# Optimization experiments

Measured on AMD Instinct MI355X. Metric: run time of the kernel, lower is better.

Reference implementation:

```python
import jax
import jax.numpy as jnp
from jax import lax

D_MODEL = 1024
BATCH = 32
SEQ = 2048
DEPTH = 1

HEAD_DIM = 64
FOX_HEADS = D_MODEL // (2 * HEAD_DIM)
NSA_HEADS = D_MODEL // (2 * HEAD_DIM)
NSA_KV_HEADS = max(1, NSA_HEADS // 4)
MIX_WIDTH = (FOX_HEADS + NSA_HEADS) * HEAD_DIM
CMP_LEN = 32
CMP_STRIDE = 16
CMP_HIDDEN = 2 * HEAD_DIM
SEL_BLOCK = 64
SEL_TOPK = 16
WINDOW = 512
Q_BLOCK = 128
SEL_CHUNK = 16
N_BRANCH = 3
MEM_LEN = 256
CROSS_HEADS = 4
CROSS_HEAD_DIM = D_MODEL // CROSS_HEADS
MLP_HIDDEN = 4 * D_MODEL
ROPE_THETA = 10000.0
RMS_EPS = 1e-6
NEG_BIG = -1e30
FORCE_SCORE = 1e4

FOX_QKV = FOX_HEADS * HEAD_DIM
NSA_Q = NSA_HEADS * HEAD_DIM
NSA_KV = NSA_KV_HEADS * HEAD_DIM
IN_SPLITS = (FOX_QKV, FOX_QKV, FOX_QKV, FOX_HEADS, NSA_Q, NSA_KV, NSA_KV, NSA_KV, NSA_KV, NSA_KV, NSA_KV, NSA_HEADS * N_BRANCH)
IN_COLS = sum(IN_SPLITS)


def _rms_norm(x, g):
    xf = x.astype(jnp.float32)
    y = xf * lax.rsqrt(jnp.mean(xf * xf, axis=-1, keepdims=True) + RMS_EPS)
    return (y * g.astype(jnp.float32)).astype(x.dtype)


def _rope(x, pos):
    half = x.shape[-1] // 2
    inv = ROPE_THETA ** (-jnp.arange(half, dtype=jnp.float32) / half)
    ang = pos.astype(jnp.float32)[:, None] * inv[None, :]
    cos, sin = jnp.cos(ang), jnp.sin(ang)
    xf = x.astype(jnp.float32)
    x1, x2 = xf[..., :half], xf[..., half:]
    return jnp.concatenate([x1 * cos - x2 * sin, x2 * cos + x1 * sin], axis=-1).astype(x.dtype)


def _split_cols(a, sizes):
    out, lo = [], 0
    for s in sizes:
        out.append(a[..., lo:lo + s])
        lo += s
    return out


def _fox_attention(q, k, v, log_f):
    T = q.shape[2]
    scale = q.shape[-1] ** -0.5
    c = jnp.cumsum(log_f, axis=-1)
    outs = []
    for i in range(T // Q_BLOCK):
        lo, hi = i * Q_BLOCK, (i + 1) * Q_BLOCK
        s = jnp.einsum('bhqd,bhkd->bhqk', q[:, :, lo:hi], k[:, :, :hi]).astype(jnp.float32) * scale
        s = s + c[:, :, lo:hi, None] - c[:, :, None, :hi]
        causal = jnp.arange(lo, hi)[:, None] >= jnp.arange(hi)[None, :]
        s = jnp.where(causal, s, -jnp.inf)
        p = jax.nn.softmax(s, axis=-1).astype(v.dtype)
        outs.append(jnp.einsum('bhqk,bhkd->bhqd', p, v[:, :, :hi]))
    return jnp.concatenate(outs, axis=2)


def _nsa_attention(q, k_cmp, v_cmp, k_slc, v_slc, k_win, v_win, gate_logits,
                   w_ck1, w_ck2, w_cv1, w_cv2, pe_k, pe_v):
    B, T, H, dh = q.shape
    G = k_cmp.shape[1]
    R = H // G
    scale = dh ** -0.5
    pos = jnp.arange(T)
    qg = q.reshape(B, T, G, R, dh).transpose(0, 2, 3, 1, 4)

    n_cmp = (T - CMP_LEN) // CMP_STRIDE + 1
    starts = jnp.arange(n_cmp) * CMP_STRIDE
    blk_idx = starts[:, None] + jnp.arange(CMP_LEN)[None, :]

    def compress(a, pe, w1, w2):
        blk = a[:, :, blk_idx] + pe
        flat = blk.reshape(B, G, n_cmp, CMP_LEN * dh)
        return jax.nn.silu(flat @ w1) @ w2

    kc = compress(k_cmp, pe_k, w_ck1, w_ck2)
    vc = compress(v_cmp, pe_v, w_cv1, w_cv2)
    s_c = jnp.einsum('bgrtd,bgnd->bgrtn', qg, kc).astype(jnp.float32) * scale
    valid_c = (starts + CMP_LEN - 1)[None, :] <= pos[:, None]
    s_c = jnp.where(valid_c, s_c, NEG_BIG)
    p_c = jax.nn.softmax(s_c, axis=-1) * jnp.any(valid_c, axis=-1)[:, None].astype(jnp.float32)
    o_cmp = jnp.einsum('bgrtn,bgnd->bgrtd', p_c.astype(vc.dtype), vc)

    n_sel = T // SEL_BLOCK
    sel_lo = jnp.arange(n_sel) * SEL_BLOCK
    overlap = ((starts[:, None] < sel_lo[None, :] + SEL_BLOCK)
               & (starts[:, None] + CMP_LEN > sel_lo[None, :])).astype(jnp.float32)
    imp = jnp.einsum('bgrtn,nj->bgtj', p_c, overlap)
    cur = pos // SEL_BLOCK
    jb = jnp.arange(n_sel)
    is_cur = jb[None, :] == cur[:, None]
    is_fixed = (jb[None, :] == 0) | (jb[None, :] == cur[:, None] - 1)
    imp = jnp.where(is_cur, 2.0 * FORCE_SCORE, jnp.where(is_fixed, FORCE_SCORE, imp))
    imp = jnp.where(jb[None, :] <= cur[:, None], imp, -1.0)
    n_top = min(SEL_TOPK, n_sel)
    _, top_idx = lax.top_k(imp, n_top)

    q_rot = _rope(qg, pos)
    ks_blk = _rope(k_slc, pos).reshape(B, G, n_sel, SEL_BLOCK, dh)
    vs_blk = v_slc.reshape(B, G, n_sel, SEL_BLOCK, dh)
    n_ch = T // SEL_CHUNK
    q_ch = q_rot.reshape(B, G, R, n_ch, SEL_CHUNK, dh).transpose(3, 0, 1, 2, 4, 5)
    i_ch = top_idx.reshape(B, G, n_ch, SEL_CHUNK, n_top).transpose(2, 0, 1, 3, 4)
    t_ch = pos.reshape(n_ch, SEL_CHUNK)
    bi = jnp.arange(B)[:, None, None, None]
    gi = jnp.arange(G)[None, :, None, None]
    n_keys = n_top * SEL_BLOCK

    def sel_step(args):
        qc, ic, tc = args
        kg = ks_blk[bi, gi, ic].reshape(B, G, SEL_CHUNK, n_keys, dh)
        vg = vs_blk[bi, gi, ic].reshape(B, G, SEL_CHUNK, n_keys, dh)
        kpos = (ic[..., None] * SEL_BLOCK + jnp.arange(SEL_BLOCK)).reshape(B, G, SEL_CHUNK, n_keys)
        mask = kpos <= tc[:, None]
        s = jnp.einsum('bgrcd,bgckd->bgrck', qc, kg).astype(jnp.float32) * scale
        s = jnp.where(mask[:, :, None], s, -jnp.inf)
        p = jax.nn.softmax(s, axis=-1).astype(vg.dtype)
        return jnp.einsum('bgrck,bgckd->bgrcd', p, vg)

    o_slc = lax.map(sel_step, (q_ch, i_ch, t_ch))
    o_slc = o_slc.transpose(1, 2, 3, 0, 4, 5).reshape(B, G, R, T, dh)

    pad = ((0, 0), (0, 0), (WINDOW, 0), (0, 0))
    kw = jnp.pad(_rope(k_win, pos), pad)
    vw = jnp.pad(v_win, pad)
    n_qb = T // Q_BLOCK
    q_blk = q_rot.reshape(B, G, R, n_qb, Q_BLOCK, dh).transpose(3, 0, 1, 2, 4, 5)

    def win_step(args):
        qb, i = args
        lo = i * Q_BLOCK
        kb = lax.dynamic_slice_in_dim(kw, lo, Q_BLOCK + WINDOW, axis=2)
        vb = lax.dynamic_slice_in_dim(vw, lo, Q_BLOCK + WINDOW, axis=2)
        qpos = lo + jnp.arange(Q_BLOCK)
        kpos = lo - WINDOW + jnp.arange(Q_BLOCK + WINDOW)
        mask = ((kpos[None, :] <= qpos[:, None]) & (kpos[None, :] > qpos[:, None] - WINDOW)
                & (kpos[None, :] >= 0))
        s = jnp.einsum('bgrqd,bgkd->bgrqk', qb, kb).astype(jnp.float32) * scale
        s = jnp.where(mask, s, -jnp.inf)
        p = jax.nn.softmax(s, axis=-1).astype(vb.dtype)
        return jnp.einsum('bgrqk,bgkd->bgrqd', p, vb)

    o_win = lax.map(win_step, (q_blk, jnp.arange(n_qb)))
    o_win = o_win.transpose(1, 2, 3, 0, 4, 5).reshape(B, G, R, T, dh)

    gts = jax.nn.sigmoid(gate_logits.astype(jnp.float32)).astype(q.dtype)
    gts = gts.reshape(B, T, G, R, N_BRANCH).transpose(0, 2, 3, 1, 4)[..., None]
    o = gts[..., 0, :] * o_cmp + gts[..., 1, :] * o_slc + gts[..., 2, :] * o_win
    return o.transpose(0, 3, 1, 2, 4).reshape(B, T, H * dh)


def _hybrid_mixer(n, w_in, b_forget, w_ck1, w_ck2, w_cv1, w_cv2, pe_k, pe_v, w_out):
    B, T, _ = n.shape
    proj = n @ w_in
    fq, fk, fv, ff, nq, kc, vc, ks, vs, kw, vw, ng = _split_cols(proj, IN_SPLITS)

    def heads(a, h):
        return a.reshape(B, T, h, HEAD_DIM).transpose(0, 2, 1, 3)

    log_f = jax.nn.log_sigmoid((ff + b_forget).astype(jnp.float32)).transpose(0, 2, 1)
    o_fox = _fox_attention(heads(fq, FOX_HEADS), heads(fk, FOX_HEADS), heads(fv, FOX_HEADS), log_f)
    o_fox = o_fox.transpose(0, 2, 1, 3).reshape(B, T, FOX_QKV)
    o_nsa = _nsa_attention(nq.reshape(B, T, NSA_HEADS, HEAD_DIM),
                           heads(kc, NSA_KV_HEADS), heads(vc, NSA_KV_HEADS),
                           heads(ks, NSA_KV_HEADS), heads(vs, NSA_KV_HEADS),
                           heads(kw, NSA_KV_HEADS), heads(vw, NSA_KV_HEADS),
                           ng.reshape(B, T, NSA_HEADS, N_BRANCH),
                           w_ck1, w_ck2, w_cv1, w_cv2, pe_k, pe_v)
    return jnp.concatenate([o_fox, o_nsa], axis=-1) @ w_out


def _memory_cross_attention(n, m, w_q, w_kv, w_o):
    B, T, D = n.shape
    M = m.shape[1]
    q = (n @ w_q).reshape(B, T, CROSS_HEADS, CROSS_HEAD_DIM)
    kv = (m @ w_kv).reshape(B, M, 2, CROSS_HEADS, CROSS_HEAD_DIM)
    k, v = kv[:, :, 0], kv[:, :, 1]
    s = jnp.einsum('bthd,bmhd->bhtm', q, k).astype(jnp.float32) * (CROSS_HEAD_DIM ** -0.5)
    p = jax.nn.softmax(s, axis=-1).astype(v.dtype)
    o = jnp.einsum('bhtm,bmhd->bthd', p, v).reshape(B, T, D)
    return o @ w_o


def _sq_relu_mlp(n, w_up, w_down):
    return jnp.square(jax.nn.relu(n @ w_up)) @ w_down


def setup_inputs(seed: int = 0) -> dict:
    key = jax.random.key(seed)
    ks = jax.random.split(key, 23)
    f32 = jnp.float32
    L = DEPTH

    def dense(k, shape, fan_in):
        return jax.random.normal(k, shape, f32) * fan_in ** -0.5

    def gain(k, dim):
        return 1.0 + 0.05 * jax.random.normal(k, (L, dim), f32)

    return {
        'x': jax.random.normal(ks[0], (BATCH, SEQ, D_MODEL), f32),
        'mem': jax.random.normal(ks[1], (BATCH, MEM_LEN, D_MODEL), f32),
        'g_mix_pre': gain(ks[2], D_MODEL),
        'w_in': dense(ks[3], (L, D_MODEL, IN_COLS), D_MODEL),
        'b_forget': jax.random.uniform(ks[4], (L, FOX_HEADS), f32, 1.0, 5.0),
        'w_ck1': dense(ks[5], (L, CMP_LEN * HEAD_DIM, CMP_HIDDEN), CMP_LEN * HEAD_DIM),
        'w_ck2': dense(ks[6], (L, CMP_HIDDEN, HEAD_DIM), CMP_HIDDEN),
        'w_cv1': dense(ks[7], (L, CMP_LEN * HEAD_DIM, CMP_HIDDEN), CMP_LEN * HEAD_DIM),
        'w_cv2': dense(ks[8], (L, CMP_HIDDEN, HEAD_DIM), CMP_HIDDEN),
        'pe_k': 0.1 * jax.random.normal(ks[9], (L, CMP_LEN, HEAD_DIM), f32),
        'pe_v': 0.1 * jax.random.normal(ks[10], (L, CMP_LEN, HEAD_DIM), f32),
        'w_mix_out': dense(ks[11], (L, MIX_WIDTH, D_MODEL), MIX_WIDTH),
        'g_mix_post': gain(ks[12], D_MODEL),
        'g_x_pre': gain(ks[13], D_MODEL),
        'g_mem': gain(ks[14], D_MODEL),
        'w_xq': dense(ks[15], (L, D_MODEL, D_MODEL), D_MODEL),
        'w_xkv': dense(ks[16], (L, D_MODEL, 2 * D_MODEL), D_MODEL),
        'w_xo': dense(ks[17], (L, D_MODEL, D_MODEL), D_MODEL),
        'g_x_post': gain(ks[18], D_MODEL),
        'g_mlp_pre': gain(ks[19], D_MODEL),
        'w_up': dense(ks[20], (L, D_MODEL, MLP_HIDDEN), D_MODEL),
        'w_down': dense(ks[21], (L, MLP_HIDDEN, D_MODEL), MLP_HIDDEN),
        'g_mlp_post': gain(ks[22], D_MODEL),
    }


def reference(x, mem, g_mix_pre, w_in, b_forget, w_ck1, w_ck2, w_cv1, w_cv2, pe_k, pe_v,
              w_mix_out, g_mix_post, g_x_pre, g_mem, w_xq, w_xkv, w_xo, g_x_post,
              g_mlp_pre, w_up, w_down, g_mlp_post):
    h = x
    for l in range(DEPTH):
        n = _rms_norm(h, g_mix_pre[l])
        mix = _hybrid_mixer(n, w_in[l], b_forget[l], w_ck1[l], w_ck2[l], w_cv1[l], w_cv2[l],
# ... rest of the reference not shown
```

## Files before the change

kernel.hip:

```cpp
#include <hip/hip_runtime.h>
#include <hip/hip_cooperative_groups.h>
#include <cstdio>
#include <cstdint>
namespace cg = cooperative_groups;

#ifndef MK_ONE_LAUNCH
#define MK_ONE_LAUNCH 1
#endif

#define LAS __attribute__((address_space(3)))
typedef unsigned short bf16_t;
typedef short bf16x8 __attribute__((ext_vector_type(8)));
typedef short s16x4 __attribute__((ext_vector_type(4)));
typedef float f32x2 __attribute__((ext_vector_type(2)));
typedef float f32x4 __attribute__((ext_vector_type(4)));
typedef float f32x16 __attribute__((ext_vector_type(16)));
typedef unsigned u32x2 __attribute__((ext_vector_type(2)));
typedef unsigned u32x4 __attribute__((ext_vector_type(4)));

constexpr int BATCH = 32, SEQ = 2048, DM = 1024, MTOK = BATCH * SEQ;
constexpr int NPROJ = 3072;
constexpr int MEMLEN = 256, MMEM = BATCH * MEMLEN;
constexpr int FF = 4096;
constexpr float RMS_EPS = 1e-6f;
constexpr int C_FQ = 0, C_FK = 512, C_FV = 1024, C_NQ = 1536, C_KC = 2048, C_VC = 2176, C_KS = 2304, C_VS = 2432, C_KW = 2560, C_VW = 2688, C_FF = 2816, C_NG = 2824;

constexpr size_t MiB = 1u << 20;
constexpr size_t WS_CTL = 0;
constexpr size_t WS_WIN = 2 * MiB;
constexpr size_t WS_WOUT = 8 * MiB;
constexpr size_t WS_WXQ = 10 * MiB;
constexpr size_t WS_WXKV = 12 * MiB;
constexpr size_t WS_WXO = 16 * MiB;
constexpr size_t WS_WUP = 18 * MiB;
constexpr size_t WS_WDN = 26 * MiB;
constexpr size_t WS_WC1 = 34 * MiB;
constexpr size_t WS_ROPE = 36 * MiB;
constexpr size_t WS_BIAS1 = 37 * MiB;
constexpr size_t WS_FG = 40 * MiB;
constexpr size_t WS_C2 = 48 * MiB;
constexpr size_t WS_Y = 50 * MiB;
constexpr size_t WS_KC = 82 * MiB;
constexpr size_t WS_MN = 84 * MiB;
constexpr size_t WS_KX = 100 * MiB;
constexpr size_t WS_VT = 116 * MiB;
constexpr size_t WS_N = 132 * MiB;
constexpr size_t WS_G = 260 * MiB;
constexpr size_t WS_AO = 388 * MiB;
constexpr size_t WS_PROJ = 516 * MiB;
constexpr size_t WS_QX = 516 * MiB;
constexpr size_t WS_S = 644 * MiB;
constexpr size_t WS_U = 388 * MiB;
constexpr size_t WS_END = 900 * MiB;

constexpr int CW_QUEUE = 64;
constexpr int CW_XCNT = 16384;
constexpr int CW_NORM = 8192;

__device__ __forceinline__ unsigned pk2(float lo, float hi) {
    typedef __bf16 b2 __attribute__((ext_vector_type(2)));
    f32x2 v = {lo, hi}; b2 b = __builtin_convertvector(v, b2); return __builtin_bit_cast(unsigned, b);
}
__device__ __forceinline__ float bf_lo(unsigned u) { return __uint_as_float(u << 16); }
__device__ __forceinline__ float bf_hi(unsigned u) { return __uint_as_float(u & 0xffff0000u); }
__device__ __forceinline__ float wave_sum(float v) {
#pragma unroll
    for (int o = 1; o < 64; o <<= 1) v += __shfl_xor(v, o);
    return v;
}
__device__ __forceinline__ float wave_max(float v) {
#pragma unroll
    for (int o = 1; o < 64; o <<= 1) v = fmaxf(v, __shfl_xor(v, o));
    return v;
}

namespace pg8 {
constexpr int BM = 256, BK = 64, HALF = 128, HTB = HALF * BK * 2, STAGE_BYTES = 8 * HTB, NXCD = 8, WGM = 4;

__host__ __device__ __forceinline__ int lds_byte(int r, int c) { const int st = (r >> 4) * 2 + (c >> 5), rr = r & 15, cc = c & 31, ob = rr * 64 + cc * 2; return st * 1024 + (ob ^ (((ob >> 9) & 1) << 5)); }
__host__ __device__ __forceinline__ void stage_rc(int b, int& R, int& C) { const int st = b / 1024, sb = b % 1024, swz = sb ^ (((sb >> 9) & 1) << 5); R = (st >> 1) * 16 + swz / 64; C = (st & 1) * 32 + (swz % 64) / 2; }
__host__ __device__ __forceinline__ int perm32(int rho) { const int n = rho >> 4, i = rho & 15; return 8 * (i >> 2) + 4 * n + (i & 3); }

struct Unit { int pm, pn, z; size_t aoff, boff, coff; };
struct Gemm { const char* A; const char* Bt; unsigned lda, ldb; unsigned kstepA, kstepB; int K; };

// ... 9 lines not shown
        return true;
    }
};

template <int ACT  > struct EpiBf16 {
    static constexpr bool PERM = true;
    bf16_t* O; size_t ldc; const float* rscale = nullptr;
    __device__ __forceinline__ void operator()(const f32x4 (&acc)[2][2][4][2], const Unit& u, int wr, int wc, int fr, int fq) const {
        bf16_t* base = O + u.coff + (size_t)(wr * 64 + fr) * ldc + wc * 32 + 8 * fq;
#pragma unroll
        for (int ai = 0; ai < 2; ++ai)
#pragma unroll
            for (int m = 0; m < 4; ++m) { bf16_t* rowp = base + (size_t)(ai * HALF + m * 16) * ldc;
                const float rs = rscale ? rscale[u.pm * BM + wr * 64 + fr + ai * HALF + m * 16] : 1.f;
#pragma unroll
                for (int bj = 0; bj < 2; ++bj) { f32x4 v0 = acc[ai][bj][m][0] * rs, v1 = acc[ai][bj][m][1] * rs;
                    if (ACT == 1) {
#pragma unroll
                        for (int i = 0; i < 4; ++i) { const float a = fmaxf(v0[i], 0.f), b = fmaxf(v1[i], 0.f); v0[i] = a * a; v1[i] = b * b; } }
                    u32x4 w; w.x = pk2(v0[0], v0[1]); w.y = pk2(v0[2], v0[3]); w.z = pk2(v1[0], v1[1]); w.w = pk2(v1[2], v1[3]);
                    *(u32x4*)(rowp + bj * HALF) = w; } }
    }
};
struct EpiProj {
    static constexpr bool PERM = true;
    bf16_t* O; float* FG;
    __device__ __forceinline__ void operator()(const f32x4 (&acc)[2][2][4][2], const Unit& u, int wr, int wc, int fr, int fq) const {
        if (u.pn < 11) {
            bf16_t* base = O + u.coff + (size_t)(wr * 64 + fr) * NPROJ + wc * 32 + 8 * fq;
#pragma unroll
            for (int ai = 0; ai < 2; ++ai)
#pragma unroll
                for (int m = 0; m < 4; ++m) { bf16_t* rowp = base + (size_t)(ai * HALF + m * 16) * NPROJ;
#pragma unroll
                    for (int bj = 0; bj < 2; ++bj) { const f32x4 v0 = acc[ai][bj][m][0], v1 = acc[ai][bj][m][1];
                        u32x4 w; w.x = pk2(v0[0], v0[1]); w.y = pk2(v0[2], v0[3]); w.z = pk2(v1[0], v1[1]); w.w = pk2(v1[2], v1[3]);
                        *(u32x4*)(rowp + bj * HALF) = w; } }
        } else if (wc == 0) {
            float* base = FG + (size_t)(u.pm * BM + wr * 64 + fr) * 32 + 8 * fq;
#pragma unroll
            for (int ai = 0; ai < 2; ++ai)
#pragma unroll
                for (int m = 0; m < 4; ++m) { float* rowp = base + (size_t)(ai * HALF + m * 16) * 32;
                    *(f32x4*)(rowp) = acc[ai][0][m][0]; *(f32x4*)(rowp + 4) = acc[ai][0][m][1]; }
        }
    }
// ... 43 lines not shown
                if (fq == 0) X[(ai * HALF + wr * 64 + m * 16 + fr) * 4 + wc] = (f32x2){ms, l};
            }
        asm volatile("s_waitcnt lgkmcnt(0)" ::: "memory"); __builtin_amdgcn_s_barrier(); asm volatile("" ::: "memory");
        bf16_t* base = O + u.coff + (size_t)(wr * 64 + fr) * ldc + wc * 32 + 8 * fq;
#pragma unroll
        for (int ai = 0; ai < 2; ++ai)
#pragma unroll
            for (int m = 0; m < 4; ++m) {
                const LAS f32x4* xr = (const LAS f32x4*)(X + (ai * HALF + wr * 64 + m * 16 + fr) * 4);
                const f32x4 a = xr[0], b = xr[1];
                const float M = fmaxf(fmaxf(a[0], a[2]), fmaxf(b[0], b[2]));
                const float L = (a[1] * __builtin_amdgcn_exp2f(a[0] - M) + a[3] * __builtin_amdgcn_exp2f(a[2] - M)) + (b[1] * __builtin_amdgcn_exp2f(b[0] - M) + b[3] * __builtin_amdgcn_exp2f(b[2] - M));
                const float f = __builtin_amdgcn_exp2f(mown[ai][m] - M) / L;
                bf16_t* rowp = base + (size_t)(ai * HALF + m * 16) * ldc;
#pragma unroll
                for (int bj = 0; bj < 2; ++bj) { const f32x4 v0 = acc[ai][bj][m][0] * f, v1 = acc[ai][bj][m][1] * f;
                    u32x4 w; w.x = pk2(v0[0], v0[1]); w.y = pk2(v0[2], v0[3]); w.z = pk2(v1[0], v1[1]); w.w = pk2(v1[2], v1[3]);
                    *(u32x4*)(rowp + bj * HALF) = w; }
            }
        asm volatile("s_waitcnt lgkmcnt(0)" ::: "memory"); __builtin_amdgcn_s_barrier(); asm volatile("" ::: "memory");
    }
};

template <bool HIN_BF, bool HOUT_BF, bool NEXT> struct EpiResid {
    static constexpr bool PERM = true;
    const void* hres; void* hout; const float* gpost; float* rstd_out; float* xs; unsigned* cnt; LAS unsigned char* xl;
    __device__ __forceinline__ void stats(const float (&part)[2][4], const Unit& u, int bank, int wr, int wc, int fr, int fq) const {
        LAS float* P = (LAS float*)xl;
        LAS float* S = (LAS float*)(xl + 4096);
        const int wid = wr * 4 + wc, lane = fq * 16 + fr;
#pragma unroll
        for (int ai = 0; ai < 2; ++ai)
#pragma unroll
            for (int m = 0; m < 4; ++m) { float v = part[ai][m]; v += __shfl_xor(v, 16); v += __shfl_xor(v, 32); if (fq == 0) P[(ai * HALF + wr * 64 + m * 16 + fr) * 4 + wc] = v; }
        asm volatile("s_waitcnt lgkmcnt(0)" ::: "memory"); __builtin_amdgcn_s_barrier(); asm volatile("" ::: "memory");
        const int row = wid * 32 + (lane & 31);
        unsigned* slot = (unsigned*)(xs + ((size_t)bank * MTOK + (size_t)u.pm * BM + row) * 4);
        if (lane < 32) { const f32x4 p = *(const LAS f32x4*)(P + row * 4); const float t = (p[0] + p[1]) + (p[2] + p[3]);
            __hip_atomic_store(slot + u.pn, __float_as_uint(t), __ATOMIC_RELAXED, __HIP_MEMORY_SCOPE_AGENT); }
        asm volatile("s_waitcnt vmcnt(0)" ::: "memory");
        unsigned* c = cnt + ((size_t)bank * 256 + u.pm) * 64;
        if (lane == 0) __hip_atomic_fetch_add(c, 1u, __ATOMIC_RELAXED, __HIP_MEMORY_SCOPE_AGENT);
        if (wid == 0) {
            for (unsigned sp = 0; sp < (1u << 17); ++sp) { if ((unsigned)__builtin_amdgcn_readfirstlane(__hip_atomic_load(c, __ATOMIC_RELAXED, __HIP_MEMORY_SCOPE_AGENT)) >= 32u) break; __builtin_amdgcn_s_sleep(2); }
        }
        asm volatile("s_waitcnt vmcnt(0) lgkmcnt(0)" ::: "memory"); __builtin_amdgcn_s_barrier(); asm volatile("" ::: "memory");
        if (lane < 32) { float tot = 0.f;
#pragma unroll
            for (int t = 0; t < 4; ++t) tot += __uint_as_float(__hip_atomic_load(slot + t, __ATOMIC_RELAXED, __HIP_MEMORY_SCOPE_AGENT));
            S[row] = 1.0f / sqrtf(tot * (1.f / 1024.f) + RMS_EPS); }
        asm volatile("s_waitcnt lgkmcnt(0)" ::: "memory"); __builtin_amdgcn_s_barrier(); asm volatile("" ::: "memory");
    }
    __device__ __forceinline__ void operator()(f32x4 (&acc)[2][2][4][2], const Unit& u, int wr, int wc, int fr, int fq) const {
        const LAS float* S = (const LAS float*)(xl + 4096);
        float part[2][4];
#pragma unroll
        for (int ai = 0; ai < 2; ++ai)
#pragma unroll
            for (int m = 0; m < 4; ++m) { float sq = 0.f;
#pragma unroll
                for (int bj = 0; bj < 2; ++bj)
#pragma unroll
                    for (int n = 0; n < 2; ++n) { const f32x4 v = acc[ai][bj][m][n]; sq += (v[0] * v[0] + v[1] * v[1]) + (v[2] * v[2] + v[3] * v[3]); }
                part[ai][m] = sq; }
        const int col0 = u.pn * BM + wc * 32 + 8 * fq;
        constexpr int NPRE = HIN_BF ? 4 : 2;
        f32x4 pre[NPRE][2][2];
#pragma unroll
        for (int m = 0; m < NPRE; ++m) { const size_t off = (size_t)(u.pm * BM + wr * 64 + m * 16 + fr) * 1024 + col0;
#pragma unroll
            for (int bj = 0; bj < 2; ++bj) {
                if (HIN_BF) { const u32x4 w = *(const u32x4*)((const bf16_t*)hres + off + bj * HALF); pre[m][bj][0] = __builtin_bit_cast(f32x4, w); }
                else { pre[m][bj][0] = *(const f32x4*)((const float*)hres + off + bj * HALF); pre[m][bj][1] = *(const f32x4*)((const float*)hres + off + bj * HALF + 4); } } }
        stats(part, u, 0, wr, wc, fr, fq);
        f32x4 g[2][2];
#pragma unroll
        for (int bj = 0; bj < 2; ++bj) { g[bj][0] = *(const f32x4*)(gpost + col0 + bj * HALF); g[bj][1] = *(const f32x4*)(gpost + col0 + bj * HALF + 4); }
#pragma unroll
        for (int ai = 0; ai < 2; ++ai)
#pragma unroll
            for (int m = 0; m < 4; ++m) { const int rl = ai * HALF + wr * 64 + m * 16 + fr; const float rs = S[rl]; const size_t off = (size_t)(u.pm * BM + rl) * 1024 + col0; float sq = 0.f;
#pragma unroll
                for (int bj = 0; bj < 2; ++bj) { f32x4 h0, h1;
                    if (HIN_BF) { u32x4 w; if (ai == 0 && m < NPRE) w = __builtin_bit_cast(u32x4, pre[m < NPRE ? m : 0][bj][0]); else w = *(const u32x4*)((const bf16_t*)hres + off + bj * HALF);
                        h0 = (f32x4){bf_lo(w.x), bf_hi(w.x), bf_lo(w.y), bf_hi(w.y)}; h1 = (f32x4){bf_lo(w.z), bf_hi(w.z), bf_lo(w.w), bf_hi(w.w)}; }
                    else { if (ai == 0 && m < NPRE) { h0 = pre[m < NPRE ? m : 0][bj][0]; h1 = pre[m < NPRE ? m : 0][bj][1]; } else { h0 = *(const f32x4*)((const float*)hres + off + bj * HALF); h1 = *(const f32x4*)((const float*)hres + off + bj * HALF + 4); } }
                    h0 += acc[ai][bj][m][0] * rs * g[bj][0]; h1 += acc[ai][bj][m][1] * rs * g[bj][1];
                    if (HOUT_BF) { u32x4 w; w.x = pk2(h0[0], h0[1]); w.y = pk2(h0[2], h0[3]); w.z = pk2(h1[0], h1[1]); w.w = pk2(h1[2], h1[3]); *(u32x4*)((bf16_t*)hout + off + bj * HALF) = w; }
                    else { *(f32x4*)((float*)hout + off + bj * HALF) = h0; *(f32x4*)((float*)hout + off + bj * HALF + 4) = h1; }
                    if (NEXT) sq += ((h0[0] * h0[0] + h0[1] * h0[1]) + (h0[2] * h0[2] + h0[3] * h0[3])) + ((h1[0] * h1[0] + h1[1] * h1[1]) + (h1[2] * h1[2] + h1[3] * h1[3])); }
                part[ai][m] = sq; }
        if (NEXT) {
            stats(part, u, 1, wr, wc, fr, fq);
            if (u.pn == 0 && wc == 0 && fq == 0) {
#pragma unroll
                for (int ai = 0; ai < 2; ++ai)
#pragma unroll
                    for (int m = 0; m < 4; ++m) { const int rl = ai * HALF + wr * 64 + m * 16 + fr; rstd_out[u.pm * BM + rl] = S[rl]; }
            }
            asm volatile("s_waitcnt lgkmcnt(0)" ::: "memory"); __builtin_amdgcn_s_barrier(); asm volatile("" ::: "memory");
        }
    }
};

template <class Epi, class Sched>
__device__ __forceinline__ void gemm_phase(LAS unsigned char* lds, const Gemm g, const Sched& S, const Epi& E, const int tid) {
    const int wid = __builtin_amdgcn_readfirstlane(tid >> 6), lane = tid & 63, wr = wid >> 2, wc = wid & 3, fr = lane & 15, fq = lane >> 4;
    const int K = g.K, nt = K / BK;
    unsigned voffA[2], voffB[2];
#pragma unroll
    for (int i = 0; i < 2; ++i) { int R, C; stage_rc(tid * 16 + i * 8192, R, C); const int Rb = Epi::PERM ? ((R & ~31) + perm32(R & 31)) : R;
        voffA[i] = (unsigned)(R * g.lda + C) * 2u; voffB[i] = (unsigned)(Rb * g.ldb + C) * 2u; }
    const size_t kstepA = g.kstepA, kstepB = g.kstepB;
    const size_t hstepA = (size_t)HALF * g.lda * 2, hstepB = (size_t)HALF * g.ldb * 2;
    const unsigned ldsw = (unsigned)wid * 1024u;
    const int aoff = lds_byte(wr * 64 + fr, fq * 8), boff = lds_byte(wc * 32 + fr, fq * 8);
#define PG8_SA(b, h) (((b) * 2 + (h)) * HTB)
#define PG8_SB(b, h) ((4 + (b) * 2 + (h)) * HTB)
#define PG8_STAGE(bufoff, gbase, voff) do { _Pragma("unroll") for (int _i = 0; _i < 2; ++_i) \
        __builtin_amdgcn_global_load_lds((const unsigned*)((const char*)(gbase) + (voff)[_i]), (LAS unsigned*)(lds + (bufoff) + ldsw + _i * 8192), 16, 0, 0); } while (0)
#define PG8_LDA(dst, b, h) do { _Pragma("unroll") for (int m = 0; m < 4; ++m) _Pragma("unroll") for (int k = 0; k < 2; ++k) dst[m][k] = *(const LAS bf16x8*)(lds + PG8_SA(b, h) + aoff + m * 2048 + k * 1024); } while (0)
#define PG8_LDB(dst, b, h) do { _Pragma("unroll") for (int n = 0; n < 2; ++n) _Pragma("unroll") for (int k = 0; k < 2; ++k) dst[n][k] = *(const LAS bf16x8*)(lds + PG8_SB(b, h) + boff + n * 2048 + k * 1024); } while (0)
#define PG8_MMA(ai, bj, At, Bt) do { __builtin_amdgcn_s_setprio(1); _Pragma("unroll") for (int m = 0; m < 4; ++m) _Pragma("unroll") for (int n = 0; n < 2; ++n) _Pragma("unroll") for (int k = 0; k < 2; ++k) \
        acc[ai][bj][m][n] = __builtin_amdgcn_mfma_f32_16x16x32_bf16(Bt[n][k], At[m][k], acc[ai][bj][m][n], 0, 0, 0); __builtin_amdgcn_s_setprio(0); } while (0)
#define PG8_WAIT_V(n) asm volatile("s_waitcnt vmcnt(" #n ")" ::: "memory")
#define PG8_WAIT_L(n) asm volatile("s_waitcnt lgkmcnt(" #n ")" ::: "memory")
#define PG8_BAR __builtin_amdgcn_s_barrier()
#define PG8_SCHED __builtin_amdgcn_sched_barrier(0)
    Unit cur, nxt; int ui = 0;
    if (!S.next(0, cur)) return;
    f32x4 acc[2][2][4][2];
#pragma unroll
    for (int a = 0; a < 2; ++a)
#pragma unroll
        for (int b = 0; b < 2; ++b)
#pragma unroll
            for (int m = 0; m < 4; ++m)
#pragma unroll
                for (int n = 0; n < 2; ++n) acc[a][b][m][n] = (f32x4){0.f, 0.f, 0.f, 0.f};
    bf16x8 At[4][2], B0[2][2], B1[2][2];
    const char* cA = g.A + cur.aoff; const char* cB = g.Bt + cur.boff;
    PG8_STAGE(PG8_SB(0, 0), cB, voffB); PG8_STAGE(PG8_SB(0, 1), cB + hstepB, voffB); PG8_STAGE(PG8_SA(0, 0), cA, voffA); PG8_STAGE(PG8_SA(0, 1), cA + hstepA, voffA);
    if (wr == 1) PG8_BAR;
    PG8_WAIT_V(2); PG8_BAR;
    PG8_STAGE(PG8_SB(1, 0), cB + kstepB, voffB); PG8_STAGE(PG8_SA(1, 0), cA + kstepA, voffA); PG8_STAGE(PG8_SB(1, 1), cB + hstepB + kstepB, voffB);
    PG8_WAIT_V(6); PG8_BAR;
    for (;;) {
        const bool has_next = S.next(ui + 1, nxt);
        const char* nA = has_next ? g.A + nxt.aoff : cA; const char* nB = has_next ? g.Bt + nxt.boff : cB;
        for (int t = 0; t < nt; t += 2) {
            const bool last = (t == nt - 2);
            const char* a1 = cA + (size_t)(t + 1) * kstepA;
            const char* a2 = last ? nA : cA + (size_t)(t + 2) * kstepA; const char* b2 = last ? nB : cB + (size_t)(t + 2) * kstepB;
            const char* a3 = a2 + kstepA; const char* b3 = b2 + kstepB;
            PG8_LDB(B0, 0, 0); PG8_LDB(B1, 0, 1); PG8_SCHED; PG8_LDA(At, 0, 0); PG8_STAGE(PG8_SA(1, 1), a1 + hstepA, voffA);
            PG8_WAIT_V(8); PG8_WAIT_L(0); PG8_BAR; PG8_MMA(0, 0, At, B0); PG8_MMA(0, 1, At, B1); PG8_BAR; PG8_SCHED;
            PG8_LDA(At, 0, 1); PG8_STAGE(PG8_SB(0, 0), b2, voffB); PG8_STAGE(PG8_SB(0, 1), b2 + hstepB, voffB); PG8_STAGE(PG8_SA(0, 0), a2, voffA);
            PG8_WAIT_V(8); PG8_WAIT_L(0); PG8_BAR; PG8_MMA(1, 0, At, B0); PG8_MMA(1, 1, At, B1); PG8_BAR; PG8_SCHED;
            PG8_LDB(B0, 1, 0); PG8_LDB(B1, 1, 1); PG8_SCHED; PG8_LDA(At, 1, 0); PG8_STAGE(PG8_SA(0, 1), a2 + hstepA, voffA);
            PG8_WAIT_V(8); PG8_WAIT_L(0); PG8_BAR; PG8_MMA(0, 0, At, B0); PG8_MMA(0, 1, At, B1); PG8_BAR; PG8_SCHED;
            PG8_LDA(At, 1, 1); PG8_STAGE(PG8_SB(1, 0), b3, voffB); PG8_STAGE(PG8_SB(1, 1), b3 + hstepB, voffB); PG8_STAGE(PG8_SA(1, 0), a3, voffA);
            PG8_WAIT_V(8); PG8_WAIT_L(0); PG8_BAR; PG8_MMA(1, 0, At, B0); PG8_MMA(1, 1, At, B1); PG8_BAR; PG8_SCHED;
        }
        if (wr == 0) PG8_BAR;
        E(acc, cur, wr, wc, fr, fq);
        if (!has_next) break;
#pragma unroll
        for (int a = 0; a < 2; ++a)
#pragma unroll
            for (int b = 0; b < 2; ++b)
#pragma unroll
                for (int m = 0; m < 4; ++m)
#pragma unroll
                    for (int n = 0; n < 2; ++n) acc[a][b][m][n] = (f32x4){0.f, 0.f, 0.f, 0.f};
        cur = nxt; cA = nA; cB = nB; ++ui;
        if (wr == 1) PG8_BAR;
    }
    PG8_WAIT_V(0);
    PG8_BAR;
#undef PG8_SA
#undef PG8_SB
#undef PG8_STAGE
#undef PG8_LDA
#undef PG8_LDB
#undef PG8_MMA
#undef PG8_WAIT_V
#undef PG8_WAIT_L
#undef PG8_BAR
// ... 381 lines not shown
    if (j < 2048) { const int t = j - 1536, h = t >> 6, jj = t & 63; return 1544 + h * 64 + (jj >> 1) + 32 * (jj & 1); }
    if (j < 2176) return 2056 + (j - 2048);
    if (j < 2304) return 2184 + (j - 2176);
    if (j < 2432) { const int t = j - 2304, h = t >> 6, jj = t & 63; return 2312 + h * 64 + (jj >> 1) + 32 * (jj & 1); }
    if (j < 2560) return 2440 + (j - 2432);
    if (j < 2688) { const int t = j - 2560, h = t >> 6, jj = t & 63; return 2568 + h * 64 + (jj >> 1) + 32 * (jj & 1); }
    if (j < 2816) return 2696 + (j - 2688);
    if (j < 2824) return 1536 + (j - 2816);
    if (j < 2848) return j;
    return -1;
}
template <bool MAPPED>
__device__ __forceinline__ void transpose_item(const float* W, int K, int N, bf16_t* WT, int ndest, LAS float* scr, int item, int lane, const float* kgain = nullptr) {
    const int nblk = ndest / 32, kb = item / nblk, nb = item % nblk, k0 = 64 * kb, n0 = 32 * nb;
    const int sc = MAPPED ? win_src(n0 + (lane & 31)) : (n0 + (lane & 31));
#pragma unroll 8
    for (int i = 0; i < 32; ++i) { const int kk = 2 * i + (lane >> 5); float w = sc >= 0 ? W[(size_t)(k0 + kk) * N + sc] : 0.f; if (kgain) w *= kgain[k0 + kk]; scr[kk * 33 + (lane & 31)] = w; }
    asm volatile("s_waitcnt lgkmcnt(0)" ::: "memory");
    const int c = lane & 7;
#pragma unroll
    for (int j = 0; j < 4; ++j) { const int n = (lane >> 3) + 8 * j; const LAS float* s = scr + (8 * c) * 33 + n;
        u32x4 o; o.x = pk2(s[0 * 33], s[1 * 33]); o.y = pk2(s[2 * 33], s[3 * 33]); o.z = pk2(s[4 * 33], s[5 * 33]); o.w = pk2(s[6 * 33], s[7 * 33]);
        *(u32x4*)(WT + (size_t)(n0 + n) * K + k0 + 8 * c) = o; }
    asm volatile("s_waitcnt lgkmcnt(0)" ::: "memory");
}
template <int R>
__device__ __forceinline__ void rms_rows_to_bf16(const float* x0, const float* g, bf16_t* o0, int lane) {
    f32x4 v[R][4];
#pragma unroll
    for (int r = 0; r < R; ++r) { const f32x4* xr = (const f32x4*)(x0 + (size_t)r * 1024) + lane;
#pragma unroll
        for (int j = 0; j < 4; ++j) v[r][j] = xr[64 * j]; }
    const f32x4* gr = (const f32x4*)g + lane; f32x4 gg[4];
#pragma unroll
    for (int j = 0; j < 4; ++j) gg[j] = gr[64 * j];
#pragma unroll
    for (int r = 0; r < R; ++r) { float s = 0.f;
#pragma unroll
        for (int j = 0; j < 4; ++j) s += (v[r][j].x * v[r][j].x + v[r][j].y * v[r][j].y) + (v[r][j].z * v[r][j].z + v[r][j].w * v[r][j].w);
        const float rstd = 1.0f / sqrtf(wave_sum(s) * (1.f / 1024.f) + RMS_EPS);
        u32x2* o8 = (u32x2*)(o0 + (size_t)r * 1024) + lane;
#pragma unroll
        for (int j = 0; j < 4; ++j) { u32x2 w; w.x = pk2(v[r][j].x * rstd * gg[j].x, v[r][j].y * rstd * gg[j].y); w.y = pk2(v[r][j].z * rstd * gg[j].z, v[r][j].w * rstd * gg[j].w); o8[64 * j] = w; } }
}
template <bool NEXT, int R, bool HIN_BF, bool HOUT_BF>
__device__ __forceinline__ void residual_rows(const void* hres, const bf16_t* y, const float* gpost, void* hout, float* rstd_out, int lane) {
// ... 197 lines not shown
#define H1B ((bf16_t*)(ws + WS_S))
#define RSTD2 ((float*)(ws + WS_Y))
#define RSTD3 ((float*)(ws + WS_Y + MiB))
#define XSB ((float*)(ws + WS_Y + 2 * MiB))
    const int lo = args.ph_lo, hi_ph = args.ph_hi;
#ifndef PHASE_MASK
#define PHASE_MASK 0xffff
#endif
#define IN(k) (((PHASE_MASK >> (k)) & 1) && lo <= (k) && (k) < hi_ph)
#define SEAM(k) do { if (lo <= (k) && (k) + (((k) == 5 || (k) == 8 || (k) == 11) ? 2 : 1) < hi_ph) { if ((k) == 0) cg::this_grid().sync(); else { PHASE_IDS; xcd_barrier(ctl + CW_BAR, xcc, barst, tid); } } } while (0)

    if (IN(0)) { PHASE_IDS;
        LAS float* scr = (LAS float*)(lds + wave * 16384);
        constexpr int I_IN = 16 * 96, I_SQ = 16 * 32, I_KV = 16 * 64, I_UP = 16 * 128, I_DN = 64 * 32, I_C1 = 16 * 4;
        constexpr int NITEMS = I_IN + 3 * I_SQ + I_KV + I_UP + I_DN + 4 * I_C1;
        for (int it = gw; it < NITEMS; it += NGW) {
            int r = it;
            if (r < I_IN) { transpose_item<true>(w_in, 1024, 2848, WinT, 3072, scr, r, lane); continue; } r -= I_IN;
            if (r < I_SQ) { transpose_item<false>(w_mix_out, 1024, 1024, WoutT, 1024, scr, r, lane); continue; } r -= I_SQ;
            if (r < I_SQ) { transpose_item<false>(w_xq, 1024, 1024, WxqT, 1024, scr, r, lane, g_x_pre); continue; } r -= I_SQ;
            if (r < I_SQ) { transpose_item<false>(w_xo, 1024, 1024, WxoT, 1024, scr, r, lane); continue; } r -= I_SQ;
            if (r < I_KV) { transpose_item<false>(w_xkv, 1024, 2048, WxkvT, 2048, scr, r, lane); continue; } r -= I_KV;
            if (r < I_UP) { transpose_item<false>(w_up, 1024, 4096, WupT, 4096, scr, r, lane, g_mlp_pre); continue; } r -= I_UP;
            if (r < I_DN) { transpose_item<false>(w_down, 4096, 1024, WdnT, 1024, scr, r, lane); continue; } r -= I_DN;
            { const int q = r / I_C1, rr = r % I_C1, kv = q >> 1, a = q & 1; const float* W1 = kv ? w_cv1 : w_ck1;
              transpose_item<false>(W1 + (size_t)a * 1024 * 128, 1024, 128, Wc1T + (size_t)kv * 256 * 1024 + (size_t)a * 128 * 1024, 128, scr, rr, lane); }
        }
        for (int m = gw * 4; m < MTOK; m += NGW * 4) rms_rows_to_bf16<4>(x_ + (size_t)m * DM, g_mix_pre, NB + (size_t)m * DM, lane);
        for (int m = gw * 4; m < MMEM; m += NGW * 4) rms_rows_to_bf16<4>(mem_ + (size_t)m * DM, g_mem, MN + (size_t)m * DM, lane);
        for (int i = bx * 512 + tid; i < SEQ * 32; i += G * 512) { const int pos = i >> 5, k = i & 31;
            const float inv = powf(10000.0f, -(float)k / 32.0f); const float ang = (float)pos * inv; float sn, cs; sincosf(ang, &sn, &cs); ROPE[i] = (f32x2){cs, sn}; }
        for (int o_ = gw; o_ < 256; o_ += NGW) { const int kv = o_ >> 7, c = o_ & 127; const float* W1 = kv ? w_cv1 : w_ck1; const float* pe = kv ? pe_v : pe_k; float s = 0.f;
            for (int kk = lane; kk < 2048; kk += 64) s += pe[kk] * W1[(size_t)kk * 128 + c];
            s = wave_sum(s); if (lane == 0) BIAS1[o_] = s; }
    }
    SEAM(0);
    if (IN(1)) { PHASE_IDS;
        { pg8::Gemm g{(const char*)NB, (const char*)WinT, 1024, 1024, 128, 128, 1024}; pg8::StaticOrder S; S.init(MTOK, NPROJ, G, bx, 1024, 1024, NPROJ);
          pg8::EpiProj E{PROJ, FG}; pg8::gemm_phase(lds, g, S, E, tid); }
        { pg8::Gemm g{(const char*)MN, (const char*)WxkvT, 1024, 1024, 128, 128, 1024}; KvMemOrder S{G, bx}; EpiKvMem E{KX}; pg8::gemm_phase(lds, g, S, E, tid); }
    }
    SEAM(1);
    if (IN(2)) { PHASE_IDS;
        const int nb = G > 64 ? 64 : 0;
        if (bx < 64 || nb == 0) {
            pg8::Gemm g{(const char*)PROJ, (const char*)Wc1T, 16 * NPROJ, 1024, NPROJ * 2, 128, 1024}; CmpOrder S{nb ? 64 : G, bx}; pg8::EpiF32 E{Y, 256, 1.0f};
            pg8::gemm_phase(lds, g, S, E, tid);
// ... 59 lines not shown
                const int b = q + 8 * (u >> 7), r = u & 127;
                if (r < 64) att::nsa_unit(lds, b, r & 1, 31 - (r >> 1), PROJ, KC, FG, ROPE, AO, wave, lane);
                else { const int v = r - 64; att::fox_unit(lds, b, v & 7, 7 - (v >> 3), PROJ, C2B, (const float*)(ctl + CW_NORM + 2 * (b * 8 + (v & 7))), AO, wave, lane); }
            }
        }
    }
    SEAM(4);
    if (IN(5)) { PHASE_IDS; pg8::Gemm g{(const char*)AO, (const char*)WoutT, 1024, 1024, 128, 128, 1024}; pg8::StaticOrder S; S.init(MTOK, 1024, G, bx, 1024, 1024, 1024);
        pg8::EpiResid<false, true, true> E{x_, H1B, g_mix_post, RSTD2, XSB, ctl + CW_XCNT, lds + 131072}; pg8::gemm_phase(lds, g, S, E, tid); }
    SEAM(5);
    if (IN(7)) { PHASE_IDS; pg8::Gemm g{(const char*)H1B, (const char*)WxqT, 1024, 1024, 128, 128, 1024}; pg8::StaticOrder S; S.init(MTOK, 1024, G, bx, 1024, 1024, 1024);
        pg8::EpiBf16<0> E{QX, 1024, RSTD2}; pg8::gemm_phase(lds, g, S, E, tid); }
    SEAM(7);
    if (IN(8)) { PHASE_IDS; pg8::Gemm g{(const char*)QX, (const char*)KX, 1024, 1024, 128, 128, 256}; XAttnOrder S{G, bx, false};
        pg8::EpiSoftmax E{PB, 1024, 0.0625f * att::LOG2E, lds + 131072}; pg8::gemm_phase(lds, g, S, E, tid); }
    SEAM(8);
    if (IN(10)) { PHASE_IDS; pg8::Gemm g{(const char*)PB, (const char*)VT, 1024, 8192, 128, 128, 256}; XAttnOrder S{G, bx, true};
        pg8::EpiBf16<0> E{XOIN, 1024}; pg8::gemm_phase(lds, g, S, E, tid); }
    SEAM(10);
    if (IN(11)) { PHASE_IDS; pg8::Gemm g{(const char*)XOIN, (const char*)WxoT, 1024, 1024, 128, 128, 1024}; pg8::StaticOrder S; S.init(MTOK, 1024, G, bx, 1024, 1024, 1024);
        pg8::EpiResid<true, true, true> E{H1B, GB, g_x_post, RSTD3, XSB + (size_t)2 * MTOK * 4, ctl + CW_XCNT + 2 * 256 * 64, lds + 131072}; pg8::gemm_phase(lds, g, S, E, tid); }
    SEAM(11);
    if (IN(13)) { PHASE_IDS; pg8::Gemm g{(const char*)GB, (const char*)WupT, 1024, 1024, 128, 128, 1024}; pg8::StaticOrder S; S.init(MTOK, FF, G, bx, 1024, 1024, FF);
        pg8::EpiBf16<1> E{UB, FF, RSTD3}; pg8::gemm_phase(lds, g, S, E, tid); }
    SEAM(13);
    if (IN(14)) { PHASE_IDS; pg8::Gemm g{(const char*)UB, (const char*)WdnT, FF, FF, 128, 128, FF}; pg8::StaticOrder S; S.init(MTOK, 1024, G, bx, FF, FF, 1024);
        pg8::EpiResid<true, false, false> E{GB, OUTP, g_mlp_post, nullptr, XSB + (size_t)4 * MTOK * 4, ctl + CW_XCNT + 4 * 256 * 64, lds + 131072}; pg8::gemm_phase(lds, g, S, E, tid); }
#undef IN
#undef SEAM
}

extern "C" void kernel_launch(void* const* d_in, const int* in_sizes, int n_in, void* d_out, int out_size, void* d_ws, size_t ws_size, hipStream_t stream) {
    static int grid = 0;
    if (grid == 0) {
        if (n_in != 23 || out_size != MTOK * DM || ws_size < WS_END) { fprintf(stderr, "kernel_launch: unexpected problem (n_in %d, out %d, ws %zu)\n", n_in, out_size, ws_size); grid = -1; return; }
        int dev = 0, cus = 0, per_cu = 0;
        hipGetDevice(&dev); hipDeviceGetAttribute(&cus, hipDeviceAttributeMultiprocessorCount, dev);
        if (hipFuncSetAttribute((const void*)layer_fwd, hipFuncAttributeMaxDynamicSharedMemorySize, LDS_BYTES) != hipSuccess) { fprintf(stderr, "kernel_launch: hipFuncSetAttribute failed\n"); grid = -1; return; }
        if (hipOccupancyMaxActiveBlocksPerMultiprocessor(&per_cu, (const void*)layer_fwd, NWAVES * 64, LDS_BYTES) != hipSuccess || per_cu < 1) { fprintf(stderr, "kernel_launch: occupancy query says %d\n", per_cu); per_cu = 1; }
        (void)hipGetLastError();
        grid = cus;
    }
    if (grid < 0) return;
    if (hipMemsetAsync((char*)d_ws + WS_CTL, 0, 1 << 20, stream) != hipSuccess) { fprintf(stderr, "kernel_launch: memset failed\n"); return; }
    Args a{};
    for (int i = 0; i < 23; ++i) a.in[i] = (const float*)d_in[i];
    a.out = (float*)d_out; a.ws = (unsigned char*)d_ws;
#if MK_ONE_LAUNCH
    a.ph_lo = 0; a.ph_hi = NPHASE;
    void* kargs[] = {&a};
// ... 7 lines not shown
```

Measured before the change: 2.956 ms.

## Run MLP down-projection in FP8 with scaled weights and FP8 hidden activations

The up-projection epilogue now writes relu² activations as FP8 e4m3, clamped to ±448, instead of bf16. The down-projection weights are transposed into scaled FP8. The down GEMM then uses the 16x16x128 f8f6f4 MFMA, reinterpreting the bf16 tile machinery with K halved in element units, and unscales the result in the residual epilogue. The aim is to halve the bytes of the large FF=4096 activation and weight traffic and to double MFMA throughput for the largest GEMM. The cost is reduced precision, since activations may saturate or underflow in e4m3. The change also adds s_nop padding before the epilogue for the inline-asm MFMA hazard.

```diff
diff --git a/kernel.hip b/kernel.hip
--- a/kernel.hip
+++ b/kernel.hip
@@ -17,12 +17,15 @@
 typedef float f32x16 __attribute__((ext_vector_type(16)));
 typedef unsigned u32x2 __attribute__((ext_vector_type(2)));
 typedef unsigned u32x4 __attribute__((ext_vector_type(4)));
+typedef int i32x4 __attribute__((ext_vector_type(4)));
+typedef int i32x8 __attribute__((ext_vector_type(8)));
 
 constexpr int BATCH = 32, SEQ = 2048, DM = 1024, MTOK = BATCH * SEQ;
 constexpr int NPROJ = 3072;
 constexpr int MEMLEN = 256, MMEM = BATCH * MEMLEN;
 constexpr int FF = 4096;
 constexpr float RMS_EPS = 1e-6f;
+constexpr int WDN_SHIFT = 10; constexpr float WDN_SCALE = (float)(1 << WDN_SHIFT);
 constexpr int C_FQ = 0, C_FK = 512, C_FV = 1024, C_NQ = 1536, C_KC = 2048, C_VC = 2176, C_KS = 2304, C_VS = 2432, C_KW = 2560, C_VW = 2688, C_FF = 2816, C_NG = 2824;
 
 constexpr size_t MiB = 1u << 20;
@@ -61,6 +64,10 @@
     typedef __bf16 b2 __attribute__((ext_vector_type(2)));
     f32x2 v = {lo, hi}; b2 b = __builtin_convertvector(v, b2); return __builtin_bit_cast(unsigned, b);
 }
+__device__ __forceinline__ unsigned pk4_f8(float a, float b, float c, float d) {
+    a = __builtin_amdgcn_fmed3f(a, -448.f, 448.f); b = __builtin_amdgcn_fmed3f(b, -448.f, 448.f); c = __builtin_amdgcn_fmed3f(c, -448.f, 448.f); d = __builtin_amdgcn_fmed3f(d, -448.f, 448.f);
+    int w = __builtin_amdgcn_cvt_pk_fp8_f32(a, b, 0, false); w = __builtin_amdgcn_cvt_pk_fp8_f32(c, d, w, true); return (unsigned)w;
+}
 __device__ __forceinline__ float bf_lo(unsigned u) { return __uint_as_float(u << 16); }
 __device__ __forceinline__ float bf_hi(unsigned u) { return __uint_as_float(u & 0xffff0000u); }
 __device__ __forceinline__ float wave_sum(float v) {
@@ -116,6 +123,24 @@
                     *(u32x4*)(rowp + bj * HALF) = w; } }
     }
 };
+struct EpiF8Relu2 {
+    static constexpr bool PERM = true;
+    unsigned char* O; size_t ldc; const float* rscale;
+    __device__ __forceinline__ void operator()(const f32x4 (&acc)[2][2][4][2], const Unit& u, int wr, int wc, int fr, int fq) const {
+        unsigned char* base = O + u.coff + (size_t)(wr * 64 + fr) * ldc + wc * 32 + 8 * fq;
+#pragma unroll
+        for (int ai = 0; ai < 2; ++ai)
+#pragma unroll
+            for (int m = 0; m < 4; ++m) { unsigned char* rowp = base + (size_t)(ai * HALF + m * 16) * ldc;
+                const float rs = rscale[u.pm * BM + wr * 64 + fr + ai * HALF + m * 16];
+#pragma unroll
+                for (int bj = 0; bj < 2; ++bj) { f32x4 v0 = acc[ai][bj][m][0] * rs, v1 = acc[ai][bj][m][1] * rs;
+#pragma unroll
+                    for (int i = 0; i < 4; ++i) { const float a = fmaxf(v0[i], 0.f), b = fmaxf(v1[i], 0.f); v0[i] = a * a; v1[i] = b * b; }
+                    u32x2 w; w.x = pk4_f8(v0[0], v0[1], v0[2], v0[3]); w.y = pk4_f8(v1[0], v1[1], v1[2], v1[3]);
+                    *(u32x2*)(rowp + bj * HALF) = w; } }
+    }
+};
 struct EpiProj {
     static constexpr bool PERM = true;
     bf16_t* O; float* FG;
@@ -205,8 +230,9 @@
     }
 };
 
-template <bool HIN_BF, bool HOUT_BF, bool NEXT> struct EpiResid {
+template <bool HIN_BF, bool HOUT_BF, bool NEXT, int ASHIFT = 0> struct EpiResid {
     static constexpr bool PERM = true;
+    static constexpr float asc = 1.f / (float)(1 << ASHIFT);
     const void* hres; void* hout; const float* gpost; float* rstd_out; float* xs; unsigned* cnt; LAS unsigned char* xl;
     __device__ __forceinline__ void stats(const float (&part)[2][4], const Unit& u, int bank, int wr, int wc, int fr, int fq) const {
         LAS float* P = (LAS float*)xl;
@@ -245,7 +271,7 @@
                 for (int bj = 0; bj < 2; ++bj)
 #pragma unroll
                     for (int n = 0; n < 2; ++n) { const f32x4 v = acc[ai][bj][m][n]; sq += (v[0] * v[0] + v[1] * v[1]) + (v[2] * v[2] + v[3] * v[3]); }
-                part[ai][m] = sq; }
+                part[ai][m] = sq * (asc * asc); }
         const int col0 = u.pn * BM + wc * 32 + 8 * fq;
         constexpr int NPRE = HIN_BF ? 4 : 2;
         f32x4 pre[NPRE][2][2];
@@ -262,7 +288,7 @@
 #pragma unroll
         for (int ai = 0; ai < 2; ++ai)
 #pragma unroll
-            for (int m = 0; m < 4; ++m) { const int rl = ai * HALF + wr * 64 + m * 16 + fr; const float rs = S[rl]; const size_t off = (size_t)(u.pm * BM + rl) * 1024 + col0; float sq = 0.f;
+            for (int m = 0; m < 4; ++m) { const int rl = ai * HALF + wr * 64 + m * 16 + fr; const float rs = S[rl] * asc; const size_t off = (size_t)(u.pm * BM + rl) * 1024 + col0; float sq = 0.f;
 #pragma unroll
                 for (int bj = 0; bj < 2; ++bj) { f32x4 h0, h1;
                     if (HIN_BF) { u32x4 w; if (ai == 0 && m < NPRE) w = __builtin_bit_cast(u32x4, pre[m < NPRE ? m : 0][bj][0]); else w = *(const u32x4*)((const bf16_t*)hres + off + bj * HALF);
@@ -286,7 +312,8 @@
     }
 };
 
-template <class Epi, class Sched>
+__device__ __forceinline__ i32x8 cat8(const bf16x8& lo, const bf16x8& hi) { return __builtin_shufflevector(__builtin_bit_cast(i32x4, lo), __builtin_bit_cast(i32x4, hi), 0, 1, 2, 3, 4, 5, 6, 7); }
+template <bool F8 = false, class Epi, class Sched>
 __device__ __forceinline__ void gemm_phase(LAS unsigned char* lds, const Gemm g, const Sched& S, const Epi& E, const int tid) {
     const int wid = __builtin_amdgcn_readfirstlane(tid >> 6), lane = tid & 63, wr = wid >> 2, wc = wid & 3, fr = lane & 15, fq = lane >> 4;
     const int K = g.K, nt = K / BK;
@@ -304,8 +331,9 @@
         __builtin_amdgcn_global_load_lds((const unsigned*)((const char*)(gbase) + (voff)[_i]), (LAS unsigned*)(lds + (bufoff) + ldsw + _i * 8192), 16, 0, 0); } while (0)
 #define PG8_LDA(dst, b, h) do { _Pragma("unroll") for (int m = 0; m < 4; ++m) _Pragma("unroll") for (int k = 0; k < 2; ++k) dst[m][k] = *(const LAS bf16x8*)(lds + PG8_SA(b, h) + aoff + m * 2048 + k * 1024); } while (0)
 #define PG8_LDB(dst, b, h) do { _Pragma("unroll") for (int n = 0; n < 2; ++n) _Pragma("unroll") for (int k = 0; k < 2; ++k) dst[n][k] = *(const LAS bf16x8*)(lds + PG8_SB(b, h) + boff + n * 2048 + k * 1024); } while (0)
-#define PG8_MMA(ai, bj, At, Bt) do { __builtin_amdgcn_s_setprio(1); _Pragma("unroll") for (int m = 0; m < 4; ++m) _Pragma("unroll") for (int n = 0; n < 2; ++n) _Pragma("unroll") for (int k = 0; k < 2; ++k) \
-        acc[ai][bj][m][n] = __builtin_amdgcn_mfma_f32_16x16x32_bf16(Bt[n][k], At[m][k], acc[ai][bj][m][n], 0, 0, 0); __builtin_amdgcn_s_setprio(0); } while (0)
+#define PG8_MMA(ai, bj, At, Bt) do { __builtin_amdgcn_s_setprio(1); _Pragma("unroll") for (int m = 0; m < 4; ++m) _Pragma("unroll") for (int n = 0; n < 2; ++n) { \
+        if (F8) asm volatile("v_mfma_f32_16x16x128_f8f6f4 %0, %1, %2, %0" : "+v"(acc[ai][bj][m][n]) : "v"(cat8(Bt[n][0], Bt[n][1])), "v"(cat8(At[m][0], At[m][1]))); \
+        else { _Pragma("unroll") for (int k = 0; k < 2; ++k) acc[ai][bj][m][n] = __builtin_amdgcn_mfma_f32_16x16x32_bf16(Bt[n][k], At[m][k], acc[ai][bj][m][n], 0, 0, 0); } } __builtin_amdgcn_s_setprio(0); } while (0)
 #define PG8_WAIT_V(n) asm volatile("s_waitcnt vmcnt(" #n ")" ::: "memory")
 #define PG8_WAIT_L(n) asm volatile("s_waitcnt lgkmcnt(" #n ")" ::: "memory")
 #define PG8_BAR __builtin_amdgcn_s_barrier()
@@ -345,8 +373,10 @@
             PG8_LDA(At, 1, 1); PG8_STAGE(PG8_SB(1, 0), b3, voffB); PG8_STAGE(PG8_SB(1, 1), b3 + hstepB, voffB); PG8_STAGE(PG8_SA(1, 0), a3, voffA);
             PG8_WAIT_V(8); PG8_WAIT_L(0); PG8_BAR; PG8_MMA(1, 0, At, B0); PG8_MMA(1, 1, At, B1); PG8_BAR; PG8_SCHED;
         }
+        if (F8) { asm volatile("s_nop 15\n\ts_nop 15" ::: "memory"); PG8_SCHED; }
         if (wr == 0) PG8_BAR;
-        E(acc, cur, wr, wc, fr, fq);
+        { int fr_e = fr, fq_e = fq; asm volatile("" : "+v"(fr_e), "+v"(fq_e));
+          E(acc, cur, wr, wc, fr_e, fq_e); }
         if (!has_next) break;
 #pragma unroll
         for (int a = 0; a < 2; ++a)
@@ -774,6 +804,18 @@
     for (int j = 0; j < 4; ++j) { const int n = (lane >> 3) + 8 * j; const LAS float* s = scr + (8 * c) * 33 + n;
         u32x4 o; o.x = pk2(s[0 * 33], s[1 * 33]); o.y = pk2(s[2 * 33], s[3 * 33]); o.z = pk2(s[4 * 33], s[5 * 33]); o.w = pk2(s[6 * 33], s[7 * 33]);
         *(u32x4*)(WT + (size_t)(n0 + n) * K + k0 + 8 * c) = o; }
+    asm volatile("s_waitcnt lgkmcnt(0)" ::: "memory");
+}
+__device__ __forceinline__ void transpose_item_f8(const float* W, int K, int N, unsigned char* WT8, LAS float* scr, int item, int lane, float wscale) {
+    const int nblk = N / 32, kb = item / nblk, nb = item % nblk, k0 = 64 * kb, n0 = 32 * nb;
+#pragma unroll 8
+    for (int i = 0; i < 32; ++i) { const int kk = 2 * i + (lane >> 5); scr[kk * 33 + (lane & 31)] = W[(size_t)(k0 + kk) * N + n0 + (lane & 31)] * wscale; }
+    asm volatile("s_waitcnt lgkmcnt(0)" ::: "memory");
+    const int c = lane & 7;
+#pragma unroll
+    for (int j = 0; j < 4; ++j) { const int n = (lane >> 3) + 8 * j; const LAS float* s = scr + (8 * c) * 33 + n;
+        u32x2 o; o.x = pk4_f8(s[0 * 33], s[1 * 33], s[2 * 33], s[3 * 33]); o.y = pk4_f8(s[4 * 33], s[5 * 33], s[6 * 33], s[7 * 33]);
+        *(u32x2*)(WT8 + (size_t)(n0 + n) * K + k0 + 8 * c) = o; }
     asm volatile("s_waitcnt lgkmcnt(0)" ::: "memory");
 }
 template <int R>
@@ -1017,7 +1059,7 @@
             if (r < I_SQ) { transpose_item<false>(w_xo, 1024, 1024, WxoT, 1024, scr, r, lane); continue; } r -= I_SQ;
             if (r < I_KV) { transpose_item<false>(w_xkv, 1024, 2048, WxkvT, 2048, scr, r, lane); continue; } r -= I_KV;
             if (r < I_UP) { transpose_item<false>(w_up, 1024, 4096, WupT, 4096, scr, r, lane, g_mlp_pre); continue; } r -= I_UP;
-            if (r < I_DN) { transpose_item<false>(w_down, 4096, 1024, WdnT, 1024, scr, r, lane); continue; } r -= I_DN;
+            if (r < I_DN) { transpose_item_f8(w_down, 4096, 1024, (unsigned char*)WdnT, scr, r, lane, WDN_SCALE); continue; } r -= I_DN;
             { const int q = r / I_C1, rr = r % I_C1, kv = q >> 1, a = q & 1; const float* W1 = kv ? w_cv1 : w_ck1;
               transpose_item<false>(W1 + (size_t)a * 1024 * 128, 1024, 128, Wc1T + (size_t)kv * 256 * 1024 + (size_t)a * 128 * 1024, 128, scr, rr, lane); }
         }
@@ -1123,10 +1165,10 @@
         pg8::EpiResid<true, true, true> E{H1B, GB, g_x_post, RSTD3, XSB + (size_t)2 * MTOK * 4, ctl + CW_XCNT + 2 * 256 * 64, lds + 131072}; pg8::gemm_phase(lds, g, S, E, tid); }
     SEAM(11);
     if (IN(13)) { PHASE_IDS; pg8::Gemm g{(const char*)GB, (const char*)WupT, 1024, 1024, 128, 128, 1024}; pg8::StaticOrder S; S.init(MTOK, FF, G, bx, 1024, 1024, FF);
-        pg8::EpiBf16<1> E{UB, FF, RSTD3}; pg8::gemm_phase(lds, g, S, E, tid); }
+        pg8::EpiF8Relu2 E{(unsigned char*)UB, FF, RSTD3}; pg8::gemm_phase(lds, g, S, E, tid); }
     SEAM(13);
-    if (IN(14)) { PHASE_IDS; pg8::Gemm g{(const char*)UB, (const char*)WdnT, FF, FF, 128, 128, FF}; pg8::StaticOrder S; S.init(MTOK, 1024, G, bx, FF, FF, 1024);
-        pg8::EpiResid<true, false, false> E{GB, OUTP, g_mlp_post, nullptr, XSB + (size_t)4 * MTOK * 4, ctl + CW_XCNT + 4 * 256 * 64, lds + 131072}; pg8::gemm_phase(lds, g, S, E, tid); }
+    if (IN(14)) { PHASE_IDS; pg8::Gemm g{(const char*)UB, (const char*)WdnT, FF / 2, FF / 2, 128, 128, FF / 2}; pg8::StaticOrder S; S.init(MTOK, 1024, G, bx, FF / 2, FF / 2, 1024);
+        pg8::EpiResid<true, false, false, WDN_SHIFT> E{GB, OUTP, g_mlp_post, nullptr, XSB + (size_t)4 * MTOK * 4, ctl + CW_XCNT + 4 * 256 * 64, lds + 131072}; pg8::gemm_phase<true>(lds, g, S, E, tid); }
 #undef IN
 #undef SEAM
 }
```

Result: faster. 2.743 ms (-7.2%).
